# Kernel optimization log

Hardware: AMD Instinct MI355X
Metric: run time of the kernel (lower is better)

## Reference

```python
"""Hybrid decoder trunk (2 layers) with Hymba-style parallel head groups.

Each layer: RMSNorm -> ONE combined input projection whose columns are partitioned
among three causal token mixers running in parallel on the same normalised input:
  A) multi-head latent attention (low-rank compressed q and kv, decoupled rotary key),
  B) differential attention (two softmax maps per head, difference weights the values,
     learned lambda, per-head RMSNorm scaled by (1 - lambda_init)),
  C) sliding-window (128) grouped-query attention with learned per-head sinks, in banded
     128-position blocks.
Head-group outputs are concatenated and passed through ONE output projection, added to the
residual; then RMSNorm -> dense SwiGLU FFN -> residual. A single T5 relative-position bias
table (32 causal log buckets x heads of B and C) is shared by both layers. 16 learned meta
tokens are prepended (positions 0..15) in a leading 128-slot block (slots 16..127 are
masked padding), so real tokens start exactly on a block boundary; they are dropped at the end.

Inputs: x (BATCH, SEQ, D_MODEL) float32 plus parameters (see setup_inputs).
Output: (BATCH, SEQ, D_MODEL).
"""
import math
import jax, jax.numpy as jnp
from jax import lax

D_MODEL = 1024
BATCH = 4
SEQ = 8192
DEPTH = 2

N_META = 16
BLK = 128
META_BLK = BLK

MLA_HEADS = 6
MLA_Q_RANK = 256
MLA_KV_RANK = 128
MLA_NOPE = 64
MLA_ROPE = 32
MLA_V = 64
ROPE_THETA = 10000.0

DIFF_HEADS = 4
DIFF_QK = 32
DIFF_V = 2 * DIFF_QK

SWA_HEADS = 6
SWA_KV_HEADS = 2
SWA_HD = 64
WINDOW = 128

REL_BUCKETS = 32
REL_MAX_DIST = 128
N_BIAS_HEADS = DIFF_HEADS + SWA_HEADS

D_FF = -(-(8 * D_MODEL) // (3 * 256)) * 256
NEG_INF = -1e30

IN_WIDTHS = (MLA_Q_RANK, MLA_KV_RANK, MLA_ROPE,
             DIFF_HEADS * 2 * DIFF_QK, DIFF_HEADS * 2 * DIFF_QK, DIFF_HEADS * DIFF_V,
             SWA_HEADS * SWA_HD, SWA_KV_HEADS * SWA_HD, SWA_KV_HEADS * SWA_HD)
D_IN = sum(IN_WIDTHS)
IN_OFFSETS = tuple(sum(IN_WIDTHS[:i + 1]) for i in range(len(IN_WIDTHS) - 1))
D_MIX = MLA_HEADS * MLA_V + DIFF_HEADS * DIFF_V + SWA_HEADS * SWA_HD


def rms_norm(x, g, eps=1e-6):
    xf = x.astype(jnp.float32)
    y = xf * lax.rsqrt(jnp.mean(xf * xf, axis=-1, keepdims=True) + eps)
    return (y * g.astype(jnp.float32)).astype(x.dtype)


def rotate(x, cos, sin):
    x1, x2 = jnp.split(x, 2, axis=-1)
    return jnp.concatenate([x1 * cos - x2 * sin, x2 * cos + x1 * sin], axis=-1)


def t5_bucket(q_pos, k_pos):
    """Causal T5 bucket of distance n = q_pos - k_pos >= 0."""
    n = jnp.maximum(q_pos - k_pos, 0)
    max_exact = REL_BUCKETS // 2
    nf = jnp.maximum(n, max_exact).astype(jnp.float32)
    large = max_exact + (jnp.log(nf / max_exact) / math.log(REL_MAX_DIST / max_exact)
                         * (REL_BUCKETS - max_exact)).astype(jnp.int32)
    large = jnp.minimum(large, REL_BUCKETS - 1)
    return jnp.where(n < max_exact, n, large)


def masked_softmax(logits, mask):
    z = jnp.where(mask, logits.astype(jnp.float32), NEG_INF)
    return jax.nn.softmax(z, axis=-1)


def mla_mixer(c_q, c_kv, k_rope, q_norm, w_qb, kv_norm, w_kvb, cos, sin, idx, valid):
    B, L, _ = c_q.shape
    q = (rms_norm(c_q, q_norm) @ w_qb).reshape(B, L, MLA_HEADS, MLA_NOPE + MLA_ROPE)
    q_nope = q[..., :MLA_NOPE]
    q_rot = rotate(q[..., MLA_NOPE:], cos[None, :, None], sin[None, :, None])
    kv = (rms_norm(c_kv, kv_norm) @ w_kvb).reshape(B, L, MLA_HEADS, MLA_NOPE + MLA_V)
    k_nope, v = kv[..., :MLA_NOPE], kv[..., MLA_NOPE:]
    k_rot = rotate(k_rope, cos[None], sin[None])
    scale = (MLA_NOPE + MLA_ROPE) ** -0.5

    def one_block(i):
        s = i * BLK
        qn = lax.dynamic_slice_in_dim(q_nope, s, BLK, axis=1)
        qr = lax.dynamic_slice_in_dim(q_rot, s, BLK, axis=1)
        logits = (jnp.einsum('bqhd,bkhd->bhqk', qn, k_nope)
                  + jnp.einsum('bqhd,bkd->bhqk', qr, k_rot)) * scale
        q_idx = s + jnp.arange(BLK)
        mask = (idx[None, :] <= q_idx[:, None]) & valid[None, :]
        p = masked_softmax(logits, mask).astype(v.dtype)
        return jnp.einsum('bhqk,bkhd->bqhd', p, v)

    out = lax.map(one_block, jnp.arange(L // BLK))
    return out.transpose(1, 0, 2, 3, 4).reshape(B, L, MLA_HEADS * MLA_V)


def diff_mixer(q, k, v, lam_p, sub_g, lam_init, bias_tab, pos, idx, valid):
    B, L, _ = q.shape
    q = q.reshape(B, L, DIFF_HEADS, 2, DIFF_QK)
    k = k.reshape(B, L, DIFF_HEADS, 2, DIFF_QK)
    v = v.reshape(B, L, DIFF_HEADS, DIFF_V)
    lp = lam_p.astype(jnp.float32)
    lam = jnp.exp(jnp.sum(lp[0] * lp[1])) - jnp.exp(jnp.sum(lp[2] * lp[3])) + lam_init
    scale = DIFF_QK ** -0.5

    def one_block(i):
        s = i * BLK
        qb = lax.dynamic_slice_in_dim(q, s, BLK, axis=1)
        q_idx = s + jnp.arange(BLK)
        q_pos = lax.dynamic_slice_in_dim(pos, s, BLK)
        bias = bias_tab[t5_bucket(q_pos[:, None], pos[None, :])]
        bias = bias.transpose(2, 0, 1).astype(jnp.float32)
        logits = jnp.einsum('bqhcd,bkhcd->bchqk', qb, k).astype(jnp.float32) * scale + bias[None, None]
        mask = (idx[None, :] <= q_idx[:, None]) & valid[None, :]
        p = masked_softmax(logits, mask)
        attn = (p[:, 0] - lam * p[:, 1]).astype(v.dtype)
        return jnp.einsum('bhqk,bkhd->bqhd', attn, v)

    out = lax.map(one_block, jnp.arange(L // BLK))
    out = out.transpose(1, 0, 2, 3, 4).reshape(B, L, DIFF_HEADS, DIFF_V)
    out = rms_norm(out, sub_g) * (1.0 - lam_init)
    return out.reshape(B, L, DIFF_HEADS * DIFF_V)


def swa_mixer(q, k, v, sinks, bias_tab, pos, real):
    B, L, _ = q.shape
    nb = L // BLK
    G, R = SWA_KV_HEADS, SWA_HEADS // SWA_KV_HEADS
    qb = q.reshape(B, nb, BLK, G, R, SWA_HD)
    kb = k.reshape(B, nb, BLK, G, SWA_HD)
    vb = v.reshape(B, nb, BLK, G, SWA_HD)

    def band(t, meta):
        prev = jnp.concatenate([t[:, :1], t[:, :-1]], axis=1)
        meta_b = jnp.broadcast_to(meta[:, None], (B, nb) + meta.shape[1:])
        return jnp.concatenate([meta_b, prev, t], axis=2)

    keys = band(kb, k.reshape(B, L, G, SWA_HD)[:, :N_META])
    vals = band(vb, v.reshape(B, L, G, SWA_HD)[:, :N_META])
    K = N_META + 2 * BLK
    blk = jnp.arange(nb)
    ar = jnp.arange(BLK)
    q_idx = blk[:, None] * BLK + ar[None, :]
    prev_idx = jnp.maximum(blk - 1, 0)[:, None] * BLK + ar[None, :]
    k_idx = jnp.concatenate([jnp.broadcast_to(jnp.arange(N_META), (nb, N_META)), prev_idx, q_idx], axis=1)
    in_band = jnp.arange(K) >= N_META
    q_pos, k_pos = pos[q_idx], pos[k_idx]
    causal = k_idx[:, None, :] <= q_idx[:, :, None]
    window_ok = (q_pos[:, :, None] - k_pos[:, None, :]) < WINDOW
    mask = causal & jnp.where(in_band[None, None, :], real[k_idx][:, None, :] & window_ok, True)
    bias = bias_tab[t5_bucket(q_pos[:, :, None], k_pos[:, None, :])]
    bias = bias.transpose(0, 3, 1, 2).reshape(nb, G, R, BLK, K).astype(jnp.float32)
    logits = jnp.einsum('bnqgrd,bnkgd->bngrqk', qb, keys).astype(jnp.float32) * (SWA_HD ** -0.5) + bias[None]
    logits = jnp.where(mask[None, :, None, None], logits, NEG_INF)
    sink = sinks.astype(jnp.float32).reshape(G, R)[None, None, :, :, None, None]
    m = jnp.maximum(jnp.max(logits, axis=-1, keepdims=True), sink)
    p = jnp.exp(logits - m)
    p = p / (jnp.sum(p, axis=-1, keepdims=True) + jnp.exp(sink - m))
    out = jnp.einsum('bngrqk,bnkgd->bnqgrd', p.astype(v.dtype), vals)
    return out.reshape(B, L, SWA_HEADS * SWA_HD)


def setup_inputs(seed: int = 0) -> dict:
    key = jax.random.key(seed)
    ks = jax.random.split(key, 20)
    n = jax.random.normal
    f32 = jnp.float32
    return {
        "x": n(ks[0], (BATCH, SEQ, D_MODEL), f32),
        "meta_tokens": n(ks[1], (N_META, D_MODEL), f32),
        "rel_bias": 0.5 * n(ks[2], (REL_BUCKETS, N_BIAS_HEADS), f32),
        "attn_norm": 1.0 + 0.02 * n(ks[3], (DEPTH, D_MODEL), f32),
        "w_in": n(ks[4], (DEPTH, D_MODEL, D_IN), f32) * D_MODEL ** -0.5,
        "mla_q_norm": 1.0 + 0.02 * n(ks[5], (DEPTH, MLA_Q_RANK), f32),
        "mla_w_qb": n(ks[6], (DEPTH, MLA_Q_RANK, MLA_HEADS * (MLA_NOPE + MLA_ROPE)), f32) * MLA_Q_RANK ** -0.5,
        "mla_kv_norm": 1.0 + 0.02 * n(ks[7], (DEPTH, MLA_KV_RANK), f32),
        "mla_w_kvb": n(ks[8], (DEPTH, MLA_KV_RANK, MLA_HEADS * (MLA_NOPE + MLA_V)), f32) * MLA_KV_RANK ** -0.5,
        "diff_lambda": 0.1 * n(ks[9], (DEPTH, 4, DIFF_QK), f32),
        "diff_subln": 1.0 + 0.02 * n(ks[10], (DEPTH, DIFF_V), f32),
        "swa_sinks": n(ks[11], (DEPTH, SWA_HEADS), f32),
        "w_out": n(ks[12], (DEPTH, D_MIX, D_MODEL), f32) * D_MIX ** -0.5,
        "ffn_norm": 1.0 + 0.02 * n(ks[13], (DEPTH, D_MODEL), f32),
        "w_gate": n(ks[14], (DEPTH, D_MODEL, D_FF), f32) * D_MODEL ** -0.5,
        "w_up": n(ks[15], (DEPTH, D_MODEL, D_FF), f32) * D_MODEL ** -0.5,
        "w_down": n(ks[16], (DEPTH, D_FF, D_MODEL), f32) * D_FF ** -0.5,
        "final_norm": 1.0 + 0.02 * n(ks[17], (D_MODEL,), f32),
    }


def reference(x, meta_tokens, rel_bias, attn_norm, w_in, mla_q_norm, mla_w_qb, mla_kv_norm, mla_w_kvb,
              diff_lambda, diff_subln, swa_sinks, w_out, ffn_norm, w_gate, w_up, w_down, final_norm):
    B = x.shape[0]
    meta = jnp.broadcast_to(meta_tokens.astype(x.dtype)[None], (B, N_META, D_MODEL))
    pad = jnp.zeros((B, META_BLK - N_META, D_MODEL), x.dtype)
    h = jnp.concatenate([meta, pad, x], axis=1)
    L = h.shape[1]
    idx = jnp.arange(L)
    real = idx >= META_BLK
    valid = real | (idx < N_META)
    pos = jnp.where(real, idx - META_BLK + N_META, jnp.minimum(idx, N_META - 1))
    inv_freq = ROPE_THETA ** (-jnp.arange(0, MLA_ROPE, 2, dtype=jnp.float32) / MLA_ROPE)
    ang = pos.astype(jnp.float32)[:, None] * inv_freq[None, :]
    cos, sin = jnp.cos(ang).astype(x.dtype), jnp.sin(ang).astype(x.dtype)
    bias_b, bias_c = rel_bias[:, :DIFF_HEADS], rel_bias[:, DIFF_HEADS:]

    for l in range(DEPTH):
        hn = rms_norm(h, attn_norm[l])
        proj = hn @ w_in[l]
        c_q, c_kv, k_rope, dq, dk, dv, sq, sk, sv = jnp.split(proj, IN_OFFSETS, axis=-1)
        y_a = mla_mixer(c_q, c_kv, k_rope, mla_q_norm[l], mla_w_qb[l], mla_kv_norm[l], mla_w_kvb[l],
                        cos, sin, idx, valid)
        lam_init = 0.8 - 0.6 * math.exp(-0.3 * l)
        y_b = diff_mixer(dq, dk, dv, diff_lambda[l], diff_subln[l], lam_init, bias_b, pos, idx, valid)
        y_c = swa_mixer(sq, sk, sv, swa_sinks[l], bias_c, pos, real)
        h = h + jnp.concatenate([y_a, y_b, y_c], axis=-1) @ w_out[l]
        hn = rms_norm(h, ffn_norm[l])
        h = h + (jax.nn.silu(hn @ w_gate[l]) * (hn @ w_up[l])) @ w_down[l]

    h = rms_norm(h, final_norm)
    return h[:, META_BLK:]
```

## Files before the change

kernel.hip:

```cpp
#include <hip/hip_runtime.h>
#include <hip/hip_cooperative_groups.h>
#include <cstdio>
#include <cstdint>
namespace cg = cooperative_groups;

typedef unsigned short bf16_t;
typedef short bf16x8 __attribute__((ext_vector_type(8)));
typedef float f32x4 __attribute__((ext_vector_type(4)));
typedef float f32x16 __attribute__((ext_vector_type(16)));
typedef unsigned u32x2 __attribute__((ext_vector_type(2)));
typedef unsigned u32x4 __attribute__((ext_vector_type(4)));
#define LAS __attribute__((address_space(3)))
typedef LAS unsigned char* ldsp_t;

constexpr int DM = 1024, SEQ = 8192, E = 8256  , NREAL = 32768, ROWS = 33024  ;
constexpr int DFF = 2816, N_IN = 2048, N_GU = 5632;
constexpr float LOG2E = 1.4426950408889634f;
constexpr float QSC_A = 0.10206207261596575f * LOG2E;
constexpr float QSC_D = 0.17677669529663687f * LOG2E;
constexpr float QSC_S = 0.125f * LOG2E;
constexpr float NEG = -1e30f;

constexpr size_t WS_CTL = 0;
constexpr size_t WS_ROPE = 4096;
// ... 23 lines not shown
constexpr size_t WS_END = WS_ATT_END > WS_ACT_END ? WS_ATT_END : WS_ACT_END;
static_assert(WS_END <= 512ull * 1024 * 1024, "workspace too large");
static_assert(WS_WIN % 256 == 0 && WS_H % 256 == 0 && WS_ATT % 256 == 0, "alignment");

constexpr int LDS_BYTES = 131072 + 2048;
constexpr int RS_OFF = 131072;
constexpr int SLOT_OFF = 131072 + 1024;

#ifndef EN
#define EN 0xFFFF
#endif
extern __shared__ __attribute__((aligned(16))) unsigned char lds_raw[];

struct Params {
  const float *x, *meta, *rel_bias, *attn_norm, *w_in, *q_norm, *w_qb, *kv_norm, *w_kvb, *dlam, *subln, *sinks, *w_out, *ffn_norm,
      *w_gate, *w_up, *w_down, *final_norm;
  float* out; unsigned char* ws;
};

__device__ const unsigned char T5B[129] = {0, 1, 2, 3, 4, 5, 6, 7, 8, 9, 10, 11, 12, 13, 14, 15, 16, 16, 16, 17, 17, 18, 18, 18, 19, 19, 19, 20, 20, 20, 20, 21, 21, 21, 21, 22, 22, 22, 22, 22, 23, 23, 23, 23, 23, 23, 24, 24, 24, 24, 24, 24, 25, 25, 25, 25, 25, 25, 25, 26, 26, 26, 26, 26, 26, 26, 26, 27, 27, 27, 27, 27, 27, 27, 27, 27, 27, 28, 28, 28, 28, 28, 28, 28, 28, 28, 28, 29, 29, 29, 29, 29, 29, 29, 29, 29, 29, 29, 29, 30, 30, 30, 30, 30, 30, 30, 30, 30, 30, 30, 30, 30, 30, 31, 31, 31, 31, 31, 31, 31, 31, 31, 31, 31, 31, 31, 31, 31, 31};
__device__ const float INVF[16] = {0x1.0000000000000p+0f, 0x1.1feb340000000p-1f, 0x1.43d1360000000p-2f, 0x1.6c310e0000000p-3f, 0x1.99999a0000000p-4f, 0x1.ccab860000000p-5f, 0x1.030dc40000000p-5f, 0x1.235a720000000p-6f, 0x1.47ae140000000p-7f, 0x1.7089380000000p-8f, 0x1.9e7c6e0000000p-9f, 0x1.d22a500000000p-10f, 0x1.0624de0000000p-10f, 0x1.26d42c0000000p-11f, 0x1.4b96be0000000p-12f, 0x1.74eea60000000p-13f};

typedef __bf16 bf16v2 __attribute__((ext_vector_type(2)));
typedef float f32x2 __attribute__((ext_vector_type(2)));
__device__ __forceinline__ unsigned cvt_pk_bf16(float lo, float hi) { const f32x2 v = {lo, hi}; return __builtin_bit_cast(unsigned, __builtin_convertvector(v, bf16v2)); }
__device__ __forceinline__ int launder(int x) { asm volatile("" : "+v"(x)); return x; }
__device__ __forceinline__ int ltid() { return launder((int)threadIdx.x); }
__device__ __forceinline__ float bf2f(unsigned short b) { return __uint_as_float(((unsigned)b) << 16); }
__device__ __forceinline__ unsigned short f2bf(float f) { return (unsigned short)(cvt_pk_bf16(f, f) & 0xffffu); }
__device__ __forceinline__ void store4bf(bf16_t* p, f32x4 v) { u32x2 w; w.x = cvt_pk_bf16(v[0], v[1]); w.y = cvt_pk_bf16(v[2], v[3]); *(u32x2*)p = w; }
__device__ __forceinline__ bool row_be(int r, int& b, int& e) {
  if (r < NREAL) { b = r >> 13; e = 64 + (r & 8191); return true; }
  const int m = r - NREAL; b = (m >> 4) & 3; e = m & 15; return m < 64;
}
__device__ __forceinline__ int pos_of_e(int e) { return e >= 64 ? e - 48 : e; }
__device__ __forceinline__ float wave_sum(float v) {
  v += __shfl_xor(v, 32); v += __shfl_xor(v, 16); v += __shfl_xor(v, 8); v += __shfl_xor(v, 4); v += __shfl_xor(v, 2); v += __shfl_xor(v, 1); return v;
}

constexpr int BM = 256, BK = 64, HALF = 128, HTB = HALF * BK * 2, NXCD = 8, WGM = 8;
__device__ __forceinline__ int lds_byte(int r, int c) { const int st = (r >> 4) * 2 + (c >> 5), rr = r & 15, cc = c & 31, ob = rr * 64 + cc * 2; return st * 1024 + (ob ^ (((ob >> 9) & 1) << 5)); }
__device__ __forceinline__ void stage_rc(int b, int& R, int& C) { const int st = b / 1024, sb = b % 1024, swz = sb ^ (((sb >> 9) & 1) << 5); R = (st >> 1) * 16 + swz / 64; C = (st & 1) * 32 + (swz % 64) / 2; }

__device__ __forceinline__ bool tile_order(int nM, int nN, long L, int& pm, int& pn) {
  const int nwg = nM * nN; if (L >= nwg) return false;
  int wgid = (int)L; { const int q = nwg / NXCD, r = nwg % NXCD, xcd = wgid % NXCD, off = wgid / NXCD; wgid = (xcd < r ? xcd * (q + 1) : r * (q + 1) + (xcd - r) * q) + off; }
  const int nig = WGM * nN, gid = wgid / nig, fm = gid * WGM, gsz = (nM - fm) < WGM ? (nM - fm) : WGM;
  pm = fm + ((wgid % nig) % gsz); pn = (wgid % nig) / gsz; return true;
}

#define G_SA(b, h) (lds_raw + ((b) * 2 + (h)) * HTB)
#define G_SB(b, h) (lds_raw + (4 + (b) * 2 + (h)) * HTB)
#define G_STAGE(P, BASE, LD, br, kt) do { const char* _gp = (const char*)((BASE) + (size_t)(br) * (LD) + (size_t)(kt) * BK); \
    _Pragma("unroll") for (int _i = 0; _i < 2; ++_i) \
      __builtin_amdgcn_global_load_lds((const unsigned*)(_gp + off_##BASE[_i]), (unsigned*)((P) + tid * 16 + _i * 8192), 16, 0, 0); } while (0)
#define G_LDA(dst, b, h) _Pragma("unroll") for (int m = 0; m < 4; ++m) _Pragma("unroll") for (int k = 0; k < 2; ++k) \
    dst[m][k] = *reinterpret_cast<const bf16x8*>(G_SA(b, h) + lds_byte(wr * 64 + m * 16 + fr, k * 32 + fq * 8))
#define G_LDB(dst, b, h) _Pragma("unroll") for (int n = 0; n < 2; ++n) _Pragma("unroll") for (int k = 0; k < 2; ++k) \
    dst[n][k] = *reinterpret_cast<const bf16x8*>(G_SB(b, h) + lds_byte(wc * 32 + n * 16 + fr, k * 32 + fq * 8))
#define G_MMA(ai, bj, At, Bt) do { __builtin_amdgcn_s_setprio(1); \
    _Pragma("unroll") for (int m = 0; m < 4; ++m) _Pragma("unroll") for (int n = 0; n < 2; ++n) _Pragma("unroll") for (int k = 0; k < 2; ++k) \
      acc[ai][bj][m][n] = __builtin_amdgcn_mfma_f32_16x16x32_bf16(Bt[n][k], At[m][k], acc[ai][bj][m][n], 0, 0, 0); \
    __builtin_amdgcn_s_setprio(0); } while (0)
#define WAIT_V(n) asm volatile("s_waitcnt vmcnt(" #n ")" ::: "memory")
#define WAIT_L(n) asm volatile("s_waitcnt lgkmcnt(" #n ")" ::: "memory")
#define BAR __builtin_amdgcn_s_barrier()
#define SCHED __builtin_amdgcn_sched_barrier(0)

template <class Epi>
__device__ __forceinline__ void gemm_tile(const bf16_t* __restrict__ A, int lda, const bf16_t* __restrict__ Bt, int ldb, int K, int brow, int bcol, Epi& epi) {
  const int tid = ltid(), wid = tid >> 6, lane = tid & 63, wr = wid >> 2, wc = wid & 3, fr = lane & 15, fq = lane >> 4;
  f32x4 acc[2][2][4][2];
#pragma unroll
  for (int a = 0; a < 2; ++a)
#pragma unroll
    for (int b = 0; b < 2; ++b)
#pragma unroll
      for (int m = 0; m < 4; ++m)
#pragma unroll
        for (int n = 0; n < 2; ++n) acc[a][b][m][n] = (f32x4){0.f, 0.f, 0.f, 0.f};
  bf16x8 At[4][2], B0[2][2], B1[2][2];
  const int nt = K / BK;
  unsigned off_A[2], off_Bt[2];
#pragma unroll
  for (int i = 0; i < 2; ++i) { int r_, c_; stage_rc(tid * 16 + i * 8192, r_, c_); off_A[i] = (unsigned)(r_ * lda + c_) * 2u; off_Bt[i] = (unsigned)(r_ * ldb + c_) * 2u; }
  G_STAGE(G_SB(0, 0), Bt, ldb, bcol, 0); G_STAGE(G_SA(0, 0), A, lda, brow, 0);
  G_STAGE(G_SB(0, 1), Bt, ldb, bcol + HALF, 0); G_STAGE(G_SA(0, 1), A, lda, brow + HALF, 0);
  if (wr == 1) BAR;
  WAIT_V(4); BAR;
  G_STAGE(G_SB(1, 0), Bt, ldb, bcol, 1); G_STAGE(G_SA(1, 0), A, lda, brow, 1); G_STAGE(G_SB(1, 1), Bt, ldb, bcol + HALF, 1);
  WAIT_V(6); BAR;
  for (int t = 0; t < nt - 2; t += 2) {
    G_LDB(B0, 0, 0); SCHED; G_LDA(At, 0, 0); G_STAGE(G_SA(1, 1), A, lda, brow + HALF, t + 1);
    WAIT_L(8); BAR; WAIT_L(0); G_MMA(0, 0, At, B0); BAR; SCHED;
    G_LDB(B1, 0, 1); G_STAGE(G_SB(0, 0), Bt, ldb, bcol, t + 2);
    BAR; WAIT_L(0); G_MMA(0, 1, At, B1); BAR;
    G_LDA(At, 0, 1); G_STAGE(G_SA(0, 0), A, lda, brow, t + 2);
    BAR; WAIT_L(0); G_MMA(1, 0, At, B0); BAR; SCHED;
    G_STAGE(G_SB(0, 1), Bt, ldb, bcol + HALF, t + 2);
    WAIT_V(6); BAR; G_MMA(1, 1, At, B1); BAR;
    G_LDB(B0, 1, 0); SCHED; G_LDA(At, 1, 0); G_STAGE(G_SA(0, 1), A, lda, brow + HALF, t + 2);
    WAIT_L(8); BAR; WAIT_L(0); G_MMA(0, 0, At, B0); BAR; SCHED;
    G_LDB(B1, 1, 1); G_STAGE(G_SB(1, 0), Bt, ldb, bcol, t + 3);
    BAR; WAIT_L(0); G_MMA(0, 1, At, B1); BAR;
    G_LDA(At, 1, 1); G_STAGE(G_SA(1, 0), A, lda, brow, t + 3);
    BAR; WAIT_L(0); G_MMA(1, 0, At, B0); BAR; SCHED;
    G_STAGE(G_SB(1, 1), Bt, ldb, bcol + HALF, t + 3);
    WAIT_V(6); BAR; G_MMA(1, 1, At, B1); BAR;
  }
  { G_LDB(B0, 0, 0); G_LDA(At, 0, 0); G_STAGE(G_SA(1, 1), A, lda, brow + HALF, nt - 1);
    BAR; WAIT_L(0); G_MMA(0, 0, At, B0); BAR;
    G_LDB(B1, 0, 1); BAR; WAIT_L(0); G_MMA(0, 1, At, B1); BAR;
    G_LDA(At, 0, 1); WAIT_V(4); BAR; WAIT_L(0); G_MMA(1, 0, At, B0); G_MMA(1, 1, At, B1); BAR; }
  { G_LDB(B0, 1, 0); G_LDA(At, 1, 0); WAIT_V(2); BAR; WAIT_L(0); G_MMA(0, 0, At, B0); BAR;
    G_LDB(B1, 1, 1); WAIT_V(0); BAR; WAIT_L(0); G_MMA(0, 1, At, B1); BAR;
    G_LDA(At, 1, 1); BAR; WAIT_L(0); G_MMA(1, 0, At, B0); G_MMA(1, 1, At, B1); BAR; }
  if (wr == 0) BAR;
#pragma unroll
  for (int ai = 0; ai < 2; ++ai)
#pragma unroll
    for (int m = 0; m < 4; ++m)
      epi(brow + ai * HALF + wr * 64 + m * 16 + fr, bcol + wc * 32, fq, acc[ai][0][m][0], acc[ai][0][m][1], acc[ai][1][m][0], acc[ai][1][m][1]);
  WAIT_V(0);
  __syncthreads();
}

struct EpiIn {
  bf16_t *cqkv, *ka, *qd, *kd, *vtd, *qs, *ks, *vts; const float2* rope;
  __device__ __forceinline__ void group(int row, int c32, int fq, f32x4 v0, f32x4 v1) const {
    int b, e; const bool ok = row_be(row, b, e);
    if (c32 < 512) {
      bf16_t* p = cqkv + (size_t)row * 512 + c32 + fq * 4; store4bf(p, v0); store4bf(p + 16, v1);
      if (c32 == 384 && ok) {
        const float2* rp = rope + pos_of_e(e) * 16 + fq * 4; f32x4 o0, o1;
#pragma unroll
        for (int j = 0; j < 4; ++j) { const float2 cs = rp[j]; o0[j] = v0[j] * cs.x - v1[j] * cs.y; o1[j] = v1[j] * cs.x + v0[j] * cs.y; }
#pragma unroll
        for (int h = 0; h < 6; ++h) { bf16_t* q = ka + ((size_t)(b * 6 + h) * E + e) * 96 + 64 + fq * 4; store4bf(q, o0); store4bf(q + 16, o1); }
      }
      return;
    }
    if (!ok) return;
    if (c32 < 768) { const int cc = c32 - 512, h = cc >> 6; bf16_t* p = qd + ((size_t)(b * 4 + h) * E + e) * 64 + (cc & 63) + fq * 4; store4bf(p, v0 * QSC_D); store4bf(p + 16, v1 * QSC_D); }
    else if (c32 < 1024) { const int cc = c32 - 768, h = cc >> 6; bf16_t* p = kd + ((size_t)(b * 4 + h) * E + e) * 64 + (cc & 63) + fq * 4; store4bf(p, v0); store4bf(p + 16, v1); }
    else if (c32 < 1280) { const int cc = c32 - 1024, h = cc >> 6; bf16_t* p = vtd + ((size_t)(b * 4 + h) * 64 + (cc & 63) + fq * 4) * E + e;
#pragma unroll
      for (int j = 0; j < 4; ++j) { p[(size_t)j * E] = f2bf(v0[j]); p[(size_t)(j + 16) * E] = f2bf(v1[j]); } }
    else if (c32 < 1664) { const int cc = c32 - 1280, h = cc >> 6; bf16_t* p = qs + ((size_t)(b * 6 + h) * E + e) * 64 + (cc & 63) + fq * 4; store4bf(p, v0 * QSC_S); store4bf(p + 16, v1 * QSC_S); }
    else if (c32 < 1792) { const int cc = c32 - 1664, g = cc >> 6; bf16_t* p = ks + ((size_t)(b * 2 + g) * E + e) * 64 + (cc & 63) + fq * 4; store4bf(p, v0); store4bf(p + 16, v1); }
    else if (c32 < 1920) { const int cc = c32 - 1792, g = cc >> 6; bf16_t* p = vts + ((size_t)(b * 2 + g) * 64 + (cc & 63) + fq * 4) * E + e;
#pragma unroll
      for (int j = 0; j < 4; ++j) { p[(size_t)j * E] = f2bf(v0[j]); p[(size_t)(j + 16) * E] = f2bf(v1[j]); } }
  }
  __device__ __forceinline__ void operator()(int row, int cb, int fq, f32x4 a, f32x4 b, f32x4 c, f32x4 d) const { group(row, cb, fq, a, b); group(row, cb + 128, fq, c, d); }
};

struct EpiUp {
  bf16_t *qa, *ka, *vta; const float2* rope; int brow; float rs_direct; int use_direct;
  __device__ __forceinline__ void group(int row, int c32, int fq, f32x4 v0, f32x4 v1) const {
    int b, e; if (!row_be(row, b, e)) return;
    const float rs = use_direct ? rs_direct : ((LAS const float*)(lds_raw + RS_OFF))[row - brow];
    if (c32 < 768) {
      if (c32 >= 576) return;
      const int h = c32 / 96, part = (c32 - h * 96) >> 5; const float sc = rs * QSC_A;
      bf16_t* p = qa + ((size_t)(b * 6 + h) * E + e) * 96 + part * 32 + fq * 4;
      if (part < 2) { store4bf(p, v0 * sc); store4bf(p + 16, v1 * sc); }
      else { const float2* rp = rope + pos_of_e(e) * 16 + fq * 4; f32x4 o0, o1;
#pragma unroll
        for (int j = 0; j < 4; ++j) { const float2 cs = rp[j]; o0[j] = (v0[j] * cs.x - v1[j] * cs.y) * sc; o1[j] = (v1[j] * cs.x + v0[j] * cs.y) * sc; }
        store4bf(p, o0); store4bf(p + 16, o1); }
    } else {
      const int cc = c32 - 768, h = cc >> 7, part = (cc & 127) >> 5;
      if (part < 2) { bf16_t* p = ka + ((size_t)(b * 6 + h) * E + e) * 96 + part * 32 + fq * 4; store4bf(p, v0 * rs); store4bf(p + 16, v1 * rs); }
      else { bf16_t* p = vta + ((size_t)(b * 6 + h) * 64 + (part - 2) * 32 + fq * 4) * E + e;
#pragma unroll
        for (int j = 0; j < 4; ++j) { p[(size_t)j * E] = f2bf(v0[j] * rs); p[(size_t)(j + 16) * E] = f2bf(v1[j] * rs); } }
    }
  }
  __device__ __forceinline__ void operator()(int row, int cb, int fq, f32x4 a, f32x4 b, f32x4 c, f32x4 d) const { group(row, cb, fq, a, b); group(row, cb + 128, fq, c, d); }
};

struct EpiResid {
  float* H;
  __device__ __forceinline__ void operator()(int row, int cb, int fq, f32x4 a, f32x4 b, f32x4 c, f32x4 d) const {
    float* p = H + (size_t)row * DM + cb + fq * 4;
    f32x4* p0 = (f32x4*)p; f32x4* p1 = (f32x4*)(p + 16); f32x4* p2 = (f32x4*)(p + 128); f32x4* p3 = (f32x4*)(p + 144);
    const f32x4 h0 = *p0, h1 = *p1, h2 = *p2, h3 = *p3;
    *p0 = h0 + a; *p1 = h1 + b; *p2 = h2 + c; *p3 = h3 + d;
  }
};

__device__ __forceinline__ float silu_mul(float g, float u) { return g * __builtin_amdgcn_rcpf(1.0f + __builtin_amdgcn_exp2f(-g * LOG2E)) * u; }
struct EpiGU {
  bf16_t* act;
  __device__ __forceinline__ void operator()(int row, int cb, int fq, f32x4 g0, f32x4 g1, f32x4 u0, f32x4 u1) const {
    bf16_t* p = act + (size_t)row * DFF + (cb >> 8) * 128 + (cb & 255) + fq * 4; f32x4 o0, o1;
#pragma unroll
    for (int j = 0; j < 4; ++j) { o0[j] = silu_mul(g0[j], u0[j]); o1[j] = silu_mul(g1[j], u1[j]); }
    store4bf(p, o0); store4bf(p + 16, o1);
  }
};


template <class E> struct ShiftEpi { E* e; int sh; __device__ __forceinline__ void operator()(int row, int cb, int fq, f32x4 a, f32x4 b, f32x4 c, f32x4 d) const { (*e)(row, cb + sh, fq, a, b, c, d); } };

template <class Epi, class Pre>
__device__ __forceinline__ void meta_gemm(const bf16_t* __restrict__ A, int lda, const bf16_t* __restrict__ Bt, int ldb, int N, int K, Epi& epi, Pre pre) {
  const int tid = ltid(), wid = tid >> 6, lane = tid & 63, fr = lane & 15, fq = lane >> 4;
  LAS float* part = (LAS float*)lds_raw;
  const int nunits = N / 64, ks = K / 8;
  for (int u = blockIdx.x; u < nunits; u += gridDim.x) {
    const int cb = (u >> 2) * 256 + (u & 3) * 32;
    f32x4 acc[2][2];
#pragma unroll
    for (int bj = 0; bj < 2; ++bj)
#pragma unroll
      for (int n = 0; n < 2; ++n) acc[bj][n] = (f32x4){0.f, 0.f, 0.f, 0.f};
    const bf16_t* ap = A + (size_t)(NREAL + fr) * lda + wid * ks + fq * 8;
    const bf16_t* bp = Bt + (size_t)(cb + fr) * ldb + wid * ks + fq * 8;
#pragma unroll 4
    for (int k0 = 0; k0 < ks; k0 += 32) {
      const bf16x8 a = *(const bf16x8*)(ap + k0);
#pragma unroll
      for (int bj = 0; bj < 2; ++bj)
#pragma unroll
        for (int n = 0; n < 2; ++n) { const bf16x8 b = *(const bf16x8*)(bp + (size_t)(bj * 128 + n * 16) * ldb + k0); acc[bj][n] = __builtin_amdgcn_mfma_f32_16x16x32_bf16(b, a, acc[bj][n], 0, 0, 0); }
    }
#pragma unroll
    for (int bj = 0; bj < 2; ++bj)
#pragma unroll
      for (int n = 0; n < 2; ++n)
#pragma unroll
        for (int j = 0; j < 4; ++j) part[(wid * 16 + (bj * 2 + n) * 4 + j) * 64 + lane] = acc[bj][n][j];
    __syncthreads();
    if (wid < 4) {
      f32x4 v[2][2];
#pragma unroll
      for (int bj = 0; bj < 2; ++bj)
#pragma unroll
        for (int n = 0; n < 2; ++n)
#pragma unroll
          for (int j = 0; j < 4; ++j) { float s = 0.f;
#pragma unroll
            for (int w = 0; w < 8; ++w) s += part[(w * 16 + (bj * 2 + n) * 4 + j) * 64 + lane];
            v[bj][n][j] = s; }
      pre(fr, fq);
      epi(NREAL + 16 * wid + fr, cb, fq, v[0][0], v[0][1], v[1][0], v[1][1]);
    }
    __syncthreads();
  }
}
struct NoPre { __device__ __forceinline__ void operator()(int, int) const {} };

template <class Epi>
__device__ __forceinline__ void gemm_phase(const bf16_t* A, int lda, const bf16_t* Bt, int ldb, int M, int N, int K, Epi& epi) {
  meta_gemm(A, lda, Bt, ldb, N, K, epi, NoPre());
  const int nM = M / BM, nN = N / BM;
  for (int i = 0;; ++i) {
    int pm, pn; if (!tile_order(nM, nN, (long)i * gridDim.x + blockIdx.x, pm, pn)) break;
    gemm_tile(A, lda, Bt, ldb, K, pm * BM, pn * BM, epi);
  }
}

__device__ __forceinline__ void up_phase(const bf16_t* cqkv, const bf16_t* wqb, const bf16_t* wkvb, EpiUp& epi) {
  const int tid = ltid(), wid = tid >> 6, lane = tid & 63;
  {
    epi.use_direct = 1;
    auto preq = [&](int fr, int fq) { const bf16_t* p = cqkv + (size_t)(NREAL + fr) * 512 + fq * 64; float ss = 0.f;
#pragma unroll
      for (int c = 0; c < 8; ++c) { const u32x4 w = *(const u32x4*)(p + c * 8);
#pragma unroll
        for (int q = 0; q < 4; ++q) { const float a = bf2f(w[q] & 0xffff), b = bf2f(w[q] >> 16); ss += a * a + b * b; } }
      ss += __shfl_xor(ss, 16); ss += __shfl_xor(ss, 32); epi.rs_direct = rsqrtf(ss * (1.0f / 256.0f) + 1e-6f); };
    auto prekv = [&](int fr, int fq) { const bf16_t* p = cqkv + (size_t)(NREAL + fr) * 512 + 256 + fq * 32; float ss = 0.f;
#pragma unroll
      for (int c = 0; c < 4; ++c) { const u32x4 w = *(const u32x4*)(p + c * 8);
#pragma unroll
        for (int q = 0; q < 4; ++q) { const float a = bf2f(w[q] & 0xffff), b = bf2f(w[q] >> 16); ss += a * a + b * b; } }
      ss += __shfl_xor(ss, 16); ss += __shfl_xor(ss, 32); epi.rs_direct = rsqrtf(ss * (1.0f / 128.0f) + 1e-6f); };
    meta_gemm(cqkv, 512, wqb, 256, 768, 256, epi, preq);
    ShiftEpi<EpiUp> sh{&epi, 768};
    meta_gemm(cqkv + 256, 512, wkvb, 256, 768, 256, sh, prekv);
    epi.use_direct = 0;
  }
  for (int i = 0;; ++i) {
    int pm, pn; if (!tile_order(NREAL / BM, 6, (long)i * gridDim.x + blockIdx.x, pm, pn)) break;
    const int brow = pm * BM; const bool isq = pn < 3;
    LAS float* rsb = (LAS float*)(lds_raw + RS_OFF);
    for (int rr = 0; rr < 32; ++rr) {
      const int row = brow + wid * 32 + rr; float ss;
      if (isq) { const u32x2 w = *(const u32x2*)(cqkv + (size_t)row * 512 + lane * 4);
        const float a = bf2f(w.x & 0xffff), b = bf2f(w.x >> 16), c = bf2f(w.y & 0xffff), d = bf2f(w.y >> 16); ss = a * a + b * b + c * c + d * d; }
      else { const unsigned w = *(const unsigned*)(cqkv + (size_t)row * 512 + 256 + lane * 2); const float a = bf2f(w & 0xffff), b = bf2f(w >> 16); ss = a * a + b * b; }
      ss = wave_sum(ss);
      if (lane == 0) rsb[wid * 32 + rr] = rsqrtf(ss * (isq ? 1.0f / 256.0f : 1.0f / 128.0f) + 1e-6f);
    }
    epi.brow = brow;
    if (isq) gemm_tile(cqkv, 512, wqb, 256, 256, brow, pn * BM, epi);
    else {
      struct Shift { EpiUp* e; __device__ __forceinline__ void operator()(int row, int cb, int fq, f32x4 a, f32x4 b, f32x4 c, f32x4 d) const { (*e)(row, cb + 768, fq, a, b, c, d); } } sh{&epi};
      gemm_tile(cqkv + 256, 512, wkvb, 256, 256, brow, (pn - 3) * BM, sh);
    }
  }
}

__device__ __forceinline__ void norm_phase(const float* H, const float* g, bf16_t* HN) {
  const int lane = ltid() & 63, gw = blockIdx.x * 8 + (ltid() >> 6), nw = gridDim.x * 8;
  f32x4 gv[4];
#pragma unroll
  for (int i = 0; i < 4; ++i) gv[i] = *(const f32x4*)(g + lane * 4 + 256 * i);
  for (int row = gw; row < NREAL + 64; row += nw) {
    const float* p = H + (size_t)row * DM + lane * 4; f32x4 v[4]; float ss = 0.f;
#pragma unroll
    for (int i = 0; i < 4; ++i) { v[i] = *(const f32x4*)(p + 256 * i); ss += v[i][0] * v[i][0] + v[i][1] * v[i][1] + v[i][2] * v[i][2] + v[i][3] * v[i][3]; }
    ss = wave_sum(ss); const float rs = rsqrtf(ss * (1.0f / 1024.0f) + 1e-6f);
    bf16_t* q = HN + (size_t)row * DM + lane * 4;
#pragma unroll
    for (int i = 0; i < 4; ++i) store4bf(q + 256 * i, v[i] * rs * gv[i]);
  }
}
__device__ __forceinline__ void init_phase(const float* x, const float* meta, const float* g, float* H, bf16_t* HN) {
  const int lane = ltid() & 63, gw = blockIdx.x * 8 + (ltid() >> 6), nw = gridDim.x * 8;
  f32x4 gv[4];
#pragma unroll
  for (int i = 0; i < 4; ++i) gv[i] = *(const f32x4*)(g + lane * 4 + 256 * i);
  for (int row = gw; row < ROWS; row += nw) {
    const float* p = row < NREAL ? x + (size_t)row * DM : meta + (size_t)((row - NREAL) & 15) * DM; const bool live = row < NREAL + 64;
    p += lane * 4; f32x4 v[4]; float ss = 0.f;
#pragma unroll
    for (int i = 0; i < 4; ++i) { v[i] = live ? *(const f32x4*)(p + 256 * i) : (f32x4){0.f, 0.f, 0.f, 0.f}; ss += v[i][0] * v[i][0] + v[i][1] * v[i][1] + v[i][2] * v[i][2] + v[i][3] * v[i][3]; }
    ss = wave_sum(ss); const float rs = rsqrtf(ss * (1.0f / 1024.0f) + 1e-6f);
    float* hq = H + (size_t)row * DM + lane * 4; bf16_t* q = HN + (size_t)row * DM + lane * 4;
#pragma unroll
    for (int i = 0; i < 4; ++i) { *(f32x4*)(hq + 256 * i) = v[i]; store4bf(q + 256 * i, v[i] * rs * gv[i]); }
  }
}
__device__ __forceinline__ void final_phase(const float* H, const float* g, float* out) {
  const int lane = ltid() & 63, gw = blockIdx.x * 8 + (ltid() >> 6), nw = gridDim.x * 8;
  f32x4 gv[4];
#pragma unroll
  for (int i = 0; i < 4; ++i) gv[i] = *(const f32x4*)(g + lane * 4 + 256 * i);
  for (int row = gw; row < NREAL; row += nw) {
    const float* p = H + (size_t)row * DM + lane * 4; f32x4 v[4]; float ss = 0.f;
#pragma unroll
    for (int i = 0; i < 4; ++i) { v[i] = *(const f32x4*)(p + 256 * i); ss += v[i][0] * v[i][0] + v[i][1] * v[i][1] + v[i][2] * v[i][2] + v[i][3] * v[i][3]; }
    ss = wave_sum(ss); const float rs = rsqrtf(ss * (1.0f / 1024.0f) + 1e-6f);
    float* q = out + (size_t)row * DM + lane * 4;
#pragma unroll
    for (int i = 0; i < 4; ++i) *(f32x4*)(q + 256 * i) = v[i] * rs * gv[i];
  }
}

__device__ __forceinline__ int rowmap(int id, int n) { return id == 0 ? n : id == 1 ? (n < 416 ? n : n + 96) : id == 2 ? ((n >> 7) * 256 + (n & 127)) : ((n >> 7) * 256 + 128 + (n & 127)); }
__device__ __forceinline__ void wt_job(const float* __restrict__ W, int K, int N, bf16_t* __restrict__ Wt, int ldo, int mapid, const float* __restrict__ gain, int rot) {
// ... 131 lines not shown
      s0[i] = v0 ? s0[i] : negv; s1[i] = v1 ? s1[i] : negv; }
  }
  softmax_tile(s0, s1, st, boff, vb, hh, r);
}

template <int MODE>
__device__ __forceinline__ void attn_item(const Params& P, int layer, int b, int h, int map, int qb) {
  constexpr int DK = MODE == 0 ? 96 : (MODE == 1 ? 32 : 64), KLD = MODE == 0 ? 96 : 64, NST = DK / 16, KSTR = DK * 2 + 16, CPR = DK / 8, KBUF = 64 * KSTR, VBUF = 64 * 144;
  constexpr int NKC = 64 * CPR, NLK = (NKC + 511) / 512;
  unsigned char* ws = P.ws;
  const int tid = ltid(), w = __builtin_amdgcn_readfirstlane(tid >> 6), lane = tid & 63, r = lane & 31, hh = lane >> 5;
  const ldsp_t lds = (ldsp_t)lds_raw;
  LAS float* tab = (LAS float*)(lds + 2 * KBUF + 2 * VBUF);
  const bf16_t *qp, *kp, *vp; int bcol = 0;
  if (MODE == 0) { qp = (const bf16_t*)(ws + WS_QA) + (size_t)(b * 6 + h) * E * 96; kp = (const bf16_t*)(ws + WS_KA) + (size_t)(b * 6 + h) * E * 96; vp = (const bf16_t*)(ws + WS_VTA) + (size_t)(b * 6 + h) * 64 * E; }
  else if (MODE == 1) { qp = (const bf16_t*)(ws + WS_QD) + (size_t)(b * 4 + h) * E * 64 + map * 32; kp = (const bf16_t*)(ws + WS_KD) + (size_t)(b * 4 + h) * E * 64 + map * 32; vp = (const bf16_t*)(ws + WS_VTD) + (size_t)(b * 4 + h) * 64 * E; bcol = h; }
  else { const int g = h / 3; qp = (const bf16_t*)(ws + WS_QS) + (size_t)(b * 6 + h) * E * 64; kp = (const bf16_t*)(ws + WS_KS) + (size_t)(b * 2 + g) * E * 64; vp = (const bf16_t*)(ws + WS_VTS) + (size_t)(b * 2 + g) * 64 * E; bcol = 4 + h; }
  const bool meta = qb < 0;
  const int eq0 = meta ? 0 : 64 + 256 * qb + 32 * w, e_q = eq0 + r;
  const bool active = !meta || w == 0, qvalid = !meta || (w == 0 && r < 16);
  const int posq = pos_of_e(e_q);
  if (MODE != 0) { if (tid < 129) tab[tid] = P.rel_bias[T5B[tid] * 10 + bcol] * LOG2E; }
  bf16x8 qf[NST];
#pragma unroll
  for (int s = 0; s < NST; ++s) qf[s] = qvalid ? *(const bf16x8*)(qp + (size_t)e_q * KLD + s * 16 + hh * 8) : (bf16x8){0, 0, 0, 0, 0, 0, 0, 0};
  int tstart = 1, ntl;
  if (meta) ntl = 1; else if (MODE == 2) { tstart = max(1, 4 * qb - 1); ntl = 4 * qb + 6 - tstart; } else ntl = 4 * qb + 5;
  SM sa;
  sa.m = NEG; sa.l = 0.f;
#pragma unroll
  for (int i = 0; i < 16; ++i) { sa.o0[i] = 0.f; sa.o1[i] = 0.f; }
  if (MODE == 2) { sa.m = P.sinks[layer * 6 + h] * LOG2E; sa.l = hh == 0 ? 1.f : 0.f; }
  float cfar = 0.f; if (MODE == 1) cfar = P.rel_bias[31 * 10 + bcol] * LOG2E;
  struct Stage { u32x4 k[NLK], v; };
  Stage stX, stY;
  auto issue = [&](Stage& st, int t) {
#pragma unroll
    for (int u = 0; u < NLK; ++u) { int c = tid + 512 * u; if (c >= NKC) c -= (NKC % 512 == 0 ? 512 : NKC % 512);
      const int row = c / CPR, cc = c % CPR; st.k[u] = *(const u32x4*)(kp + (size_t)(64 * t + row) * KLD + cc * 8); }
    { const int row = tid >> 3, cc = tid & 7; st.v = *(const u32x4*)(vp + (size_t)row * E + 64 * t + cc * 8); }
  };
  auto commit = [&](const Stage& st, int bufi) {
#pragma unroll
    for (int u = 0; u < NLK; ++u) { int c = tid + 512 * u; if (c >= NKC) c -= (NKC % 512 == 0 ? 512 : NKC % 512);
      const int row = c / CPR, cc = c % CPR; *(LAS u32x4*)(lds + bufi * KBUF + row * KSTR + cc * 16) = st.k[u]; }
    { const int row = tid >> 3, cc = tid & 7; *(LAS u32x4*)(lds + 2 * KBUF + bufi * VBUF + row * 144 + cc * 16) = st.v; }
  };
  auto tile_of = [&](int i) { return i == 0 ? 0 : tstart + i - 1; };
  auto skipf = [&](int t) { bool sk = !active; if (t > 0) { if (64 * t > eq0 + 31) sk = true; if (MODE == 2 && eq0 - (64 * t + 63) >= 128) sk = true; } return sk; };
  const int pr = (r & 0x13) | ((r & 4) << 1) | ((r & 8) >> 1);
  auto lookf = [&](int t) { return MODE != 0 && (t == 0 || MODE == 2 || (eq0 - (64 * t + 63) < 128)); };
  auto qk = [&](f32x16& s0, f32x16& s1, float& boff, int bufi, int t) {
    const ldsp_t kbuf = lds + bufi * KBUF;
    boff = sa.m > -1e29f ? sa.m : 0.f;
    const float init = ((MODE == 1 && !lookf(t)) ? cfar : 0.f) - boff;
#pragma unroll
    for (int q = 0; q < 16; ++q) { s0[q] = init; s1[q] = init; }
#pragma unroll
    for (int s = 0; s < NST; ++s) {
      const bf16x8 a0 = *(LAS const bf16x8*)(kbuf + pr * KSTR + s * 32 + hh * 16);
      const bf16x8 a1 = *(LAS const bf16x8*)(kbuf + (32 + pr) * KSTR + s * 32 + hh * 16);
      s0 = __builtin_amdgcn_mfma_f32_32x32x16_bf16(a0, qf[s], s0, 0, 0, 0);
      s1 = __builtin_amdgcn_mfma_f32_32x32x16_bf16(a1, qf[s], s1, 0, 0, 0);
    }
    __builtin_amdgcn_sched_group_barrier(0x100, 4, 0);
#pragma unroll
    for (int s = 0; s < NST - 2; ++s) { __builtin_amdgcn_sched_group_barrier(0x8, 2, 0); __builtin_amdgcn_sched_group_barrier(0x100, 2, 0); }
    __builtin_amdgcn_sched_group_barrier(0x8, 4, 0);
  };
  const int ntp = (ntl + 1) & ~1;
  auto tile_cl = [&](int i) { return tile_of(min(i, ntl - 1)); };
  issue(stX, 0); commit(stX, 0);
  issue(stY, tile_cl(1));
  issue(stX, tile_cl(2));
  __syncthreads();
  f32x16 sA0, sA1; float bA = 0.f;
  float negv = NEG; asm volatile("" : "+v"(negv));
#define ATT_STEP(i, ST) { \
    const int t = tile_cl(i); \
    const bool sk = (i) >= ntl || skipf(t); \
    const bool need_mask = t == 0 || (64 * t + 63 > eq0) || (MODE == 2 && (eq0 + 31 - 64 * t >= 128)); \
    const bool lookup = lookf(t); \
    const ldsp_t vbuf = lds + 2 * KBUF + ((i) & 1) * VBUF; \
    if (!sk) { \
      qk(sA0, sA1, bA, (i) & 1, t); \
      if (MODE == 0) softmax_pv<MODE, false, 2>(sA0, sA1, sa, bA, vbuf, tab, t, e_q, posq, hh, r, need_mask, negv); \
      else if (MODE == 2) softmax_pv<MODE, true, 2>(sA0, sA1, sa, bA, vbuf, tab, t, e_q, posq, hh, r, need_mask, negv); \
      else if (need_mask) softmax_pv<MODE, true, 1>(sA0, sA1, sa, bA, vbuf, tab, t, e_q, posq, hh, r, true, negv); \
      else if (lookup) softmax_pv<MODE, true, 0>(sA0, sA1, sa, bA, vbuf, tab, t, e_q, posq, hh, r, false, negv); \
      else softmax_pv<MODE, false, 0>(sA0, sA1, sa, bA, vbuf, tab, t, e_q, posq, hh, r, false, negv); \
    } \
    commit(ST, ((i) + 1) & 1);            \
    issue(ST, tile_cl((i) + 3)); \
    __syncthreads(); }
  for (int i = 0; i < ntp; i += 2) {
    ATT_STEP(i, stY)
    ATT_STEP(i + 1, stX)
  }
#undef ATT_STEP
  const float la = sa.l + __shfl_xor(sa.l, 32), ia = 1.0f / la;
  if (qvalid) {
    const int row = meta ? NREAL + 16 * b + e_q : b * SEQ + (e_q - 64);
    if (MODE == 1) {
      float* yp = (float*)(ws + WS_DTMP) + ((size_t)map * ROWS + row) * 256 + h * 64 + 4 * hh;
#pragma unroll
      for (int g = 0; g < 4; ++g) {
        *(f32x4*)(yp + 8 * g) = (f32x4){sa.o0[4 * g] * ia, sa.o0[4 * g + 1] * ia, sa.o0[4 * g + 2] * ia, sa.o0[4 * g + 3] * ia};
        *(f32x4*)(yp + 32 + 8 * g) = (f32x4){sa.o1[4 * g] * ia, sa.o1[4 * g + 1] * ia, sa.o1[4 * g + 2] * ia, sa.o1[4 * g + 3] * ia};
      }
    } else {
      const int ycol = MODE == 0 ? h * 64 : 640 + h * 64;
      bf16_t* yp = (bf16_t*)(ws + WS_HN) + (size_t)row * DM + ycol + 4 * hh;
#pragma unroll
      for (int g = 0; g < 4; ++g) {
        store4bf(yp + 8 * g, (f32x4){sa.o0[4 * g] * ia, sa.o0[4 * g + 1] * ia, sa.o0[4 * g + 2] * ia, sa.o0[4 * g + 3] * ia});
        store4bf(yp + 32 + 8 * g, (f32x4){sa.o1[4 * g] * ia, sa.o1[4 * g + 1] * ia, sa.o1[4 * g + 2] * ia, sa.o1[4 * g + 3] * ia});
      }
    }
  }
}

// ... 104 lines not shown
```

Baseline: 4.489 ms.

## Prefetch next GEMM tile during epilogue, LDS-transpose V stores, batch rms loads

The persistent GEMM loop now issues the first-K-slice loads for the next tile before running the current tile's epilogue, which overlaps epilogue stores with the next tile's loads and drops the trailing sync. V-transposed outputs of the input and up projections are staged through LDS and written as coalesced 16-byte rows instead of scattered stores. The per-row RMS statistics in the up-projection now batch 16 row loads before reducing them, the staging offset computation is simplified to a single offset, and the QK MFMA section in attention runs at raised wave priority. The risks are LDS regions overlapping the prefetched stage buffers and the extra register pressure from the batched loads.

```diff
diff --git a/kernel.hip b/kernel.hip
--- a/kernel.hip
+++ b/kernel.hip
@@ -99,8 +99,8 @@
 #define G_SA(b, h) (lds_raw + ((b) * 2 + (h)) * HTB)
 #define G_SB(b, h) (lds_raw + (4 + (b) * 2 + (h)) * HTB)
 #define G_STAGE(P, BASE, LD, br, kt) do { const char* _gp = (const char*)((BASE) + (size_t)(br) * (LD) + (size_t)(kt) * BK); \
-    _Pragma("unroll") for (int _i = 0; _i < 2; ++_i) \
-      __builtin_amdgcn_global_load_lds((const unsigned*)(_gp + off_##BASE[_i]), (unsigned*)((P) + tid * 16 + _i * 8192), 16, 0, 0); } while (0)
+    _Pragma("unroll") for (int _i = 0; _i < 2; ++_i)   \
+      __builtin_amdgcn_global_load_lds((const unsigned*)(_gp + (size_t)_i * 128 * (LD) + off_##BASE), (unsigned*)((P) + tid * 16 + _i * 8192), 16, 0, 0); } while (0)
 #define G_LDA(dst, b, h) _Pragma("unroll") for (int m = 0; m < 4; ++m) _Pragma("unroll") for (int k = 0; k < 2; ++k) \
     dst[m][k] = *reinterpret_cast<const bf16x8*>(G_SA(b, h) + lds_byte(wr * 64 + m * 16 + fr, k * 32 + fq * 8))
 #define G_LDB(dst, b, h) _Pragma("unroll") for (int n = 0; n < 2; ++n) _Pragma("unroll") for (int k = 0; k < 2; ++k) \
@@ -115,7 +115,7 @@
 #define SCHED __builtin_amdgcn_sched_barrier(0)
 
 template <class Epi>
-__device__ __forceinline__ void gemm_tile(const bf16_t* __restrict__ A, int lda, const bf16_t* __restrict__ Bt, int ldb, int K, int brow, int bcol, Epi& epi) {
+__device__ __forceinline__ void gemm_tile(const bf16_t* __restrict__ A, int lda, const bf16_t* __restrict__ Bt, int ldb, int K, int brow, int bcol, Epi& epi, bool prestaged = false, bool have_next = false, int nbrow = 0, int nbcol = 0) {
   const int tid = ltid(), wid = tid >> 6, lane = tid & 63, wr = wid >> 2, wc = wid & 3, fr = lane & 15, fq = lane >> 4;
   f32x4 acc[2][2][4][2];
 #pragma unroll
@@ -128,11 +128,12 @@
         for (int n = 0; n < 2; ++n) acc[a][b][m][n] = (f32x4){0.f, 0.f, 0.f, 0.f};
   bf16x8 At[4][2], B0[2][2], B1[2][2];
   const int nt = K / BK;
-  unsigned off_A[2], off_Bt[2];
-#pragma unroll
-  for (int i = 0; i < 2; ++i) { int r_, c_; stage_rc(tid * 16 + i * 8192, r_, c_); off_A[i] = (unsigned)(r_ * lda + c_) * 2u; off_Bt[i] = (unsigned)(r_ * ldb + c_) * 2u; }
-  G_STAGE(G_SB(0, 0), Bt, ldb, bcol, 0); G_STAGE(G_SA(0, 0), A, lda, brow, 0);
-  G_STAGE(G_SB(0, 1), Bt, ldb, bcol + HALF, 0); G_STAGE(G_SA(0, 1), A, lda, brow + HALF, 0);
+  unsigned off_A, off_Bt;
+  { int r_, c_; stage_rc(tid * 16, r_, c_); off_A = (unsigned)(r_ * lda + c_) * 2u; off_Bt = (unsigned)(r_ * ldb + c_) * 2u; }
+  if (!prestaged) {
+    G_STAGE(G_SB(0, 0), Bt, ldb, bcol, 0); G_STAGE(G_SA(0, 0), A, lda, brow, 0);
+    G_STAGE(G_SB(0, 1), Bt, ldb, bcol + HALF, 0); G_STAGE(G_SA(0, 1), A, lda, brow + HALF, 0);
+  }
   if (wr == 1) BAR;
   WAIT_V(4); BAR;
   G_STAGE(G_SB(1, 0), Bt, ldb, bcol, 1); G_STAGE(G_SA(1, 0), A, lda, brow, 1); G_STAGE(G_SB(1, 1), Bt, ldb, bcol + HALF, 1);
@@ -163,17 +164,54 @@
     G_LDB(B1, 1, 1); WAIT_V(0); BAR; WAIT_L(0); G_MMA(0, 1, At, B1); BAR;
     G_LDA(At, 1, 1); BAR; WAIT_L(0); G_MMA(1, 0, At, B0); G_MMA(1, 1, At, B1); BAR; }
   if (wr == 0) BAR;
-#pragma unroll
-  for (int ai = 0; ai < 2; ++ai)
-#pragma unroll
-    for (int m = 0; m < 4; ++m)
-      epi(brow + ai * HALF + wr * 64 + m * 16 + fr, bcol + wc * 32, fq, acc[ai][0][m][0], acc[ai][0][m][1], acc[ai][1][m][0], acc[ai][1][m][1]);
-  WAIT_V(0);
-  __syncthreads();
+  if (have_next) {
+    G_STAGE(G_SB(0, 0), Bt, ldb, nbcol, 0); G_STAGE(G_SA(0, 0), A, lda, nbrow, 0);
+    G_STAGE(G_SB(0, 1), Bt, ldb, nbcol + HALF, 0); G_STAGE(G_SA(0, 1), A, lda, nbrow + HALF, 0);
+  }
+  if constexpr (Epi::HAS_VT) {
+    const ldsp_t T = (ldsp_t)lds_raw + (wid < 4 ? 32768 + wid * 4608 : 98304 + (wid - 4) * 4608);
+#pragma unroll
+    for (int ai = 0; ai < 2; ++ai)
+#pragma unroll
+      for (int bj = 0; bj < 2; ++bj) {
+        const int c32 = bcol + wc * 32 + bj * HALF, row0 = brow + ai * HALF + wr * 64;
+        int b0, e0; row_be(row0, b0, e0); bf16_t* vbase;
+        if (epi.vt_info(c32, b0, vbase)) {
+#pragma unroll
+          for (int m = 0; m < 4; ++m) { const float sc = epi.row_scale(row0 + m * 16 + fr);
+#pragma unroll
+            for (int n = 0; n < 2; ++n)
+#pragma unroll
+              for (int j = 0; j < 4; ++j) *(LAS bf16_t*)(T + (n * 16 + fq * 4 + j) * 144 + (m * 16 + fr) * 2) = f2bf(acc[ai][bj][m][n][j] * sc); }
+          asm volatile("s_waitcnt lgkmcnt(0)" ::: "memory");
+#pragma unroll
+          for (int q = 0; q < 4; ++q) { const int ch = lane + 64 * q, d = ch >> 3, ec = ch & 7;
+            *(u32x4*)(vbase + (size_t)d * E + e0 + ec * 8) = *(LAS const u32x4*)(T + d * 144 + ec * 16); }
+          asm volatile("s_waitcnt lgkmcnt(0)" ::: "memory");
+        } else {
+#pragma unroll
+          for (int m = 0; m < 4; ++m) epi.group(row0 + m * 16 + fr, c32, fq, acc[ai][bj][m][0], acc[ai][bj][m][1]);
+        }
+      }
+  } else {
+#pragma unroll
+    for (int ai = 0; ai < 2; ++ai)
+#pragma unroll
+      for (int m = 0; m < 4; ++m)
+        epi(brow + ai * HALF + wr * 64 + m * 16 + fr, bcol + wc * 32, fq, acc[ai][0][m][0], acc[ai][0][m][1], acc[ai][1][m][0], acc[ai][1][m][1]);
+  }
+  if (!have_next) { WAIT_V(0); __syncthreads(); }
 }
 
 struct EpiIn {
+  static constexpr bool HAS_VT = true;
   bf16_t *cqkv, *ka, *qd, *kd, *vtd, *qs, *ks, *vts; const float2* rope;
+  __device__ __forceinline__ bool vt_info(int c32, int b, bf16_t*& base) const {
+    if (c32 >= 1024 && c32 < 1280) { const int cc = c32 - 1024; base = vtd + ((size_t)(b * 4 + (cc >> 6)) * 64 + (cc & 63)) * E; return true; }
+    if (c32 >= 1792 && c32 < 1920) { const int cc = c32 - 1792; base = vts + ((size_t)(b * 2 + (cc >> 6)) * 64 + (cc & 63)) * E; return true; }
+    return false;
+  }
+  __device__ __forceinline__ float row_scale(int) const { return 1.0f; }
   __device__ __forceinline__ void group(int row, int c32, int fq, f32x4 v0, f32x4 v1) const {
     int b, e; const bool ok = row_be(row, b, e);
     if (c32 < 512) {
@@ -203,6 +241,13 @@
 };
 
 struct EpiUp {
+  static constexpr bool HAS_VT = true;
+  __device__ __forceinline__ bool vt_info(int c32, int b, bf16_t*& base) const {
+    if (c32 < 768) return false;
+    const int cc = c32 - 768, h = cc >> 7, part = (cc & 127) >> 5; if (part < 2) return false;
+    base = vta + ((size_t)(b * 6 + h) * 64 + (part - 2) * 32) * E; return true;
+  }
+  __device__ __forceinline__ float row_scale(int row) const { return use_direct ? rs_direct : ((LAS const float*)(lds_raw + RS_OFF))[row - brow]; }
   bf16_t *qa, *ka, *vta; const float2* rope; int brow; float rs_direct; int use_direct;
   __device__ __forceinline__ void group(int row, int c32, int fq, f32x4 v0, f32x4 v1) const {
     int b, e; if (!row_be(row, b, e)) return;
@@ -228,6 +273,7 @@
 };
 
 struct EpiResid {
+  static constexpr bool HAS_VT = false;
   float* H;
   __device__ __forceinline__ void operator()(int row, int cb, int fq, f32x4 a, f32x4 b, f32x4 c, f32x4 d) const {
     float* p = H + (size_t)row * DM + cb + fq * 4;
@@ -239,6 +285,7 @@
 
 __device__ __forceinline__ float silu_mul(float g, float u) { return g * __builtin_amdgcn_rcpf(1.0f + __builtin_amdgcn_exp2f(-g * LOG2E)) * u; }
 struct EpiGU {
+  static constexpr bool HAS_VT = false;
   bf16_t* act;
   __device__ __forceinline__ void operator()(int row, int cb, int fq, f32x4 g0, f32x4 g1, f32x4 u0, f32x4 u1) const {
     bf16_t* p = act + (size_t)row * DFF + (cb >> 8) * 128 + (cb & 255) + fq * 4; f32x4 o0, o1;
@@ -249,7 +296,11 @@
 };
 
 
-template <class E> struct ShiftEpi { E* e; int sh; __device__ __forceinline__ void operator()(int row, int cb, int fq, f32x4 a, f32x4 b, f32x4 c, f32x4 d) const { (*e)(row, cb + sh, fq, a, b, c, d); } };
+template <class E> struct ShiftEpi { E* e; int sh; static constexpr bool HAS_VT = E::HAS_VT;
+  __device__ __forceinline__ void operator()(int row, int cb, int fq, f32x4 a, f32x4 b, f32x4 c, f32x4 d) const { (*e)(row, cb + sh, fq, a, b, c, d); }
+  __device__ __forceinline__ void group(int row, int c32, int fq, f32x4 v0, f32x4 v1) const { e->group(row, c32 + sh, fq, v0, v1); }
+  __device__ __forceinline__ bool vt_info(int c32, int b, bf16_t*& base) const { return e->vt_info(c32 + sh, b, base); }
+  __device__ __forceinline__ float row_scale(int row) const { return e->row_scale(row); } };
 
 template <class Epi, class Pre>
 __device__ __forceinline__ void meta_gemm(const bf16_t* __restrict__ A, int lda, const bf16_t* __restrict__ Bt, int ldb, int N, int K, Epi& epi, Pre pre) {
@@ -303,9 +354,11 @@
 __device__ __forceinline__ void gemm_phase(const bf16_t* A, int lda, const bf16_t* Bt, int ldb, int M, int N, int K, Epi& epi) {
   meta_gemm(A, lda, Bt, ldb, N, K, epi, NoPre());
   const int nM = M / BM, nN = N / BM;
-  for (int i = 0;; ++i) {
-    int pm, pn; if (!tile_order(nM, nN, (long)i * gridDim.x + blockIdx.x, pm, pn)) break;
-    gemm_tile(A, lda, Bt, ldb, K, pm * BM, pn * BM, epi);
+  int pm, pn; bool have = tile_order(nM, nN, blockIdx.x, pm, pn), pre = false;
+  for (int i = 1; have; ++i) {
+    int pm2 = 0, pn2 = 0; const bool have2 = tile_order(nM, nN, (long)i * gridDim.x + blockIdx.x, pm2, pn2);
+    gemm_tile(A, lda, Bt, ldb, K, pm * BM, pn * BM, epi, pre, have2, pm2 * BM, pn2 * BM);
+    pm = pm2; pn = pn2; have = have2; pre = true;
   }
 }
 
@@ -334,19 +387,23 @@
     int pm, pn; if (!tile_order(NREAL / BM, 6, (long)i * gridDim.x + blockIdx.x, pm, pn)) break;
     const int brow = pm * BM; const bool isq = pn < 3;
     LAS float* rsb = (LAS float*)(lds_raw + RS_OFF);
-    for (int rr = 0; rr < 32; ++rr) {
-      const int row = brow + wid * 32 + rr; float ss;
-      if (isq) { const u32x2 w = *(const u32x2*)(cqkv + (size_t)row * 512 + lane * 4);
-        const float a = bf2f(w.x & 0xffff), b = bf2f(w.x >> 16), c = bf2f(w.y & 0xffff), d = bf2f(w.y >> 16); ss = a * a + b * b + c * c + d * d; }
-      else { const unsigned w = *(const unsigned*)(cqkv + (size_t)row * 512 + 256 + lane * 2); const float a = bf2f(w & 0xffff), b = bf2f(w >> 16); ss = a * a + b * b; }
-      ss = wave_sum(ss);
-      if (lane == 0) rsb[wid * 32 + rr] = rsqrtf(ss * (isq ? 1.0f / 256.0f : 1.0f / 128.0f) + 1e-6f);
+    const bf16_t* rp = cqkv + (size_t)(brow + wid * 32) * 512 + (isq ? lane * 4 : 256 + lane * 2);
+    for (int r0 = 0; r0 < 32; r0 += 16) {
+      u32x2 wv[16];
+#pragma unroll
+      for (int rr = 0; rr < 16; ++rr) { if (isq) wv[rr] = *(const u32x2*)(rp + (size_t)(r0 + rr) * 512); else { wv[rr].x = *(const unsigned*)(rp + (size_t)(r0 + rr) * 512); wv[rr].y = 0u; } }
+#pragma unroll
+      for (int rr = 0; rr < 16; ++rr) {
+        const float a = bf2f(wv[rr].x & 0xffff), b = bf2f(wv[rr].x >> 16), c = bf2f(wv[rr].y & 0xffff), d = bf2f(wv[rr].y >> 16);
+        const float ss = wave_sum(a * a + b * b + c * c + d * d);
+        if (lane == 0) rsb[wid * 32 + r0 + rr] = rsqrtf(ss * (isq ? 1.0f / 256.0f : 1.0f / 128.0f) + 1e-6f);
+      }
     }
     epi.brow = brow;
     if (isq) gemm_tile(cqkv, 512, wqb, 256, 256, brow, pn * BM, epi);
     else {
-      struct Shift { EpiUp* e; __device__ __forceinline__ void operator()(int row, int cb, int fq, f32x4 a, f32x4 b, f32x4 c, f32x4 d) const { (*e)(row, cb + 768, fq, a, b, c, d); } } sh{&epi};
-      gemm_tile(cqkv + 256, 512, wkvb, 256, 256, brow, (pn - 3) * BM, sh);
+      ShiftEpi<EpiUp> sh2{&epi, 768};
+      gemm_tile(cqkv + 256, 512, wkvb, 256, 256, brow, (pn - 3) * BM, sh2);
     }
   }
 }
@@ -584,6 +641,7 @@
   auto lookf = [&](int t) { return MODE != 0 && (t == 0 || MODE == 2 || (eq0 - (64 * t + 63) < 128)); };
   auto qk = [&](f32x16& s0, f32x16& s1, float& boff, int bufi, int t) {
     const ldsp_t kbuf = lds + bufi * KBUF;
+    __builtin_amdgcn_s_setprio(1);
     boff = sa.m > -1e29f ? sa.m : 0.f;
     const float init = ((MODE == 1 && !lookf(t)) ? cfar : 0.f) - boff;
 #pragma unroll
@@ -599,6 +657,7 @@
 #pragma unroll
     for (int s = 0; s < NST - 2; ++s) { __builtin_amdgcn_sched_group_barrier(0x8, 2, 0); __builtin_amdgcn_sched_group_barrier(0x100, 2, 0); }
     __builtin_amdgcn_sched_group_barrier(0x8, 4, 0);
+    __builtin_amdgcn_s_setprio(0);
   };
   const int ntp = (ntl + 1) & ~1;
   auto tile_cl = [&](int i) { return tile_of(min(i, ntl - 1)); };
```

After: 4.483 ms. About the same (-0.1%).
